# Kernel optimization log

Hardware: AMD Instinct MI355X
Metric: run time of the kernel (lower is better)

## Reference

```python
import math
import jax, jax.numpy as jnp
from jax import lax


D_MODEL = 1024
BATCH = 2
SEQ = 16384
DEPTH = 2

HEAD_DIM = 64
GRID_W = 64
QBLOCK = 128
ROPE_THETA = 10000.0
RMS_EPS = 1e-6
A_Q_HEADS = 8
A_KV_HEADS = 2
B_GROUPS = ((128, 1), (512, 4), (2048, 16))
B_HEADS_PER_GROUP = 4
C_HEADS = 16
NA_ROWS = 8
NA_COLS = 16
MLP_HIDDEN = 4 * D_MODEL

N_EVEN = (DEPTH + 1) // 2
N_ODD = DEPTH // 2
A_Q_W = A_Q_HEADS * HEAD_DIM
A_KV_W = A_KV_HEADS * HEAD_DIM
B_W = len(B_GROUPS) * B_HEADS_PER_GROUP * HEAD_DIM
AB_IN = A_Q_W + 2 * A_KV_W + 3 * B_W
AB_OUT = A_Q_W + B_HEADS_PER_GROUP * HEAD_DIM
C_W = C_HEADS * HEAD_DIM
C_IN = 3 * C_W


def rms_norm(x, g):
    xf = x.astype(jnp.float32)
    y = xf * lax.rsqrt(jnp.mean(xf * xf, axis=-1, keepdims=True) + RMS_EPS)
    return (y * g.astype(jnp.float32)).astype(x.dtype)


def rope_cos_sin(pos, dim):
    inv_freq = ROPE_THETA ** (-jnp.arange(0, dim, 2, dtype=jnp.float32) / dim)
    ang = pos.astype(jnp.float32)[:, None] * inv_freq[None, :]
    return jnp.cos(ang), jnp.sin(ang)


def apply_rope(x, cos, sin):
    xf = x.astype(jnp.float32)
    x1, x2 = jnp.split(xf, 2, axis=-1)
    return jnp.concatenate([x1 * cos - x2 * sin, x2 * cos + x1 * sin], axis=-1).astype(x.dtype)


def apply_axial_rope(x, row_cs, col_cs):
    half = x.shape[-1] // 2
    return jnp.concatenate([apply_rope(x[..., :half], *row_cs),
                            apply_rope(x[..., half:], *col_cs)], axis=-1)


def dense_gqa_attention(q, k, v):
    b, hkv, g, s, dh = q.shape
    nb = s // QBLOCK
    scale = 1.0 / math.sqrt(dh)
    qb = jnp.moveaxis(q.reshape(b, hkv, g, nb, QBLOCK, dh), 3, 0)

    def one_block(q_blk):
        sc = jnp.einsum('bkgqd,bksd->bkgqs', q_blk, k, preferred_element_type=jnp.float32) * scale
        p = jax.nn.softmax(sc, axis=-1)
        return jnp.einsum('bkgqs,bksd->bkgqd', p.astype(v.dtype), v)

    o = lax.map(one_block, qb)
    return jnp.moveaxis(o, 0, 3).reshape(b, hkv * g, s, dh)


def gathered_attention(q, k, v, idx, extra, score_mod):
    b, h, s, dh = q.shape
    nk = idx.shape[-1]
    nb = s // QBLOCK
    scale = 1.0 / math.sqrt(dh)
    qb = jnp.moveaxis(q.reshape(b, h, nb, QBLOCK, dh), 2, 0)
    ib = idx.reshape(nb, QBLOCK, nk)
    eb = extra.reshape(nb, QBLOCK, nk)

    def one_block(args):
        q_blk, i_blk, e_blk = args
        kg = jnp.take(k, i_blk, axis=2)
        vg = jnp.take(v, i_blk, axis=2)
        sc = jnp.einsum('bhqd,bhqkd->bhqk', q_blk, kg, preferred_element_type=jnp.float32) * scale
        sc = score_mod(sc, e_blk)
        m = jnp.max(sc, axis=-1, keepdims=True)
        p = jnp.exp(sc - m)
        l = jnp.sum(p, axis=-1, keepdims=True)
        o = jnp.einsum('bhqk,bhqkd->bhqd', (p / l).astype(vg.dtype), vg)
        return o, (m + jnp.log(l))[..., 0]

    o, lse = lax.map(one_block, (qb, ib, eb))
    o = jnp.moveaxis(o, 0, 2).reshape(b, h, s, dh)
    lse = jnp.moveaxis(lse, 0, 2).reshape(b, h, s)
    return o, lse


def dilated_indices(s, window, dilation):
    half = window // (2 * dilation)
    off = dilation * jnp.arange(-half, half + 1, dtype=jnp.int32)
    pos = jnp.arange(s, dtype=jnp.int32)[:, None] + off[None, :]
    valid = (pos >= 0) & (pos < s)
    return jnp.clip(pos, 0, s - 1), valid


def neighbourhood_indices(s):
    rows = s // GRID_W
    wh = min(NA_ROWS, rows)
    t = jnp.arange(s, dtype=jnp.int32)
    r, c = t // GRID_W, t % GRID_W
    rs = jnp.clip(r - wh // 2, 0, rows - wh)
    cs = jnp.clip(c - NA_COLS // 2, 0, GRID_W - NA_COLS)
    kr = rs[:, None] + jnp.arange(wh, dtype=jnp.int32)[None, :]
    kc = cs[:, None] + jnp.arange(NA_COLS, dtype=jnp.int32)[None, :]
    idx = (kr[:, :, None] * GRID_W + kc[:, None, :]).reshape(s, wh * NA_COLS)
    dr = kr - r[:, None] + (NA_ROWS - 1)
    dc = kc - c[:, None] + (NA_COLS - 1)
    bidx = (dr[:, :, None] * (2 * NA_COLS - 1) + dc[:, None, :]).reshape(s, wh * NA_COLS)
    return idx, bidx


def mask_mod(sc, valid):
    return jnp.where(valid[None, None], sc, -jnp.inf)


def mixer_ab(h, w_in, w_out, q_gain, k_gain):
    b, s, _ = h.shape
    proj = h @ w_in
    p1 = A_Q_W
    p2 = p1 + A_KV_W
    p3 = p2 + A_KV_W
    p4 = p3 + B_W
    p5 = p4 + B_W
    qa, ka, va, qb, kb, vb = jnp.split(proj, [p1, p2, p3, p4, p5], axis=-1)
    t = jnp.arange(s, dtype=jnp.int32)

    grp = A_Q_HEADS // A_KV_HEADS
    qa = qa.reshape(b, s, A_KV_HEADS, grp, HEAD_DIM).transpose(0, 2, 3, 1, 4)
    ka = ka.reshape(b, s, A_KV_HEADS, HEAD_DIM).transpose(0, 2, 1, 3)
    va = va.reshape(b, s, A_KV_HEADS, HEAD_DIM).transpose(0, 2, 1, 3)
    row_cs = rope_cos_sin(t // GRID_W, HEAD_DIM // 2)
    col_cs = rope_cos_sin(t % GRID_W, HEAD_DIM // 2)
    qa = apply_axial_rope(rms_norm(qa, q_gain), row_cs, col_cs)
    ka = apply_axial_rope(rms_norm(ka, k_gain), row_cs, col_cs)
    oa = dense_gqa_attention(qa, ka, va)

    n_g = len(B_GROUPS)

    def heads(z):
        return z.reshape(b, s, n_g, B_HEADS_PER_GROUP, HEAD_DIM).transpose(2, 0, 3, 1, 4)

    cs1 = rope_cos_sin(t, HEAD_DIM)
    qb = apply_rope(heads(qb), *cs1)
    kb = apply_rope(heads(kb), *cs1)
    vb = heads(vb)
    outs, lses = [], []
    for gi, (window, dil) in enumerate(B_GROUPS):
        idx, valid = dilated_indices(s, window, dil)
        o_g, lse_g = gathered_attention(qb[gi], kb[gi], vb[gi], idx, valid, mask_mod)
        outs.append(o_g.astype(jnp.float32))
        lses.append(lse_g)
    wts = jax.nn.softmax(jnp.stack(lses, axis=0), axis=0)
    ob = jnp.sum(wts[..., None] * jnp.stack(outs, axis=0), axis=0).astype(h.dtype)

    o = jnp.concatenate([oa, ob], axis=1)
    return o.transpose(0, 2, 1, 3).reshape(b, s, AB_OUT) @ w_out


def mixer_c(h, w_in, w_out, rpb):
    b, s, _ = h.shape
    q, k, v = jnp.split(h @ w_in, 3, axis=-1)
    q, k, v = [z.reshape(b, s, C_HEADS, HEAD_DIM).transpose(0, 2, 1, 3) for z in (q, k, v)]
    idx, bidx = neighbourhood_indices(s)
    table = rpb.reshape(C_HEADS, -1).astype(jnp.float32)
    o, _ = gathered_attention(q, k, v, idx, bidx, lambda sc, e: sc + table[:, e][None])
    return o.transpose(0, 2, 1, 3).reshape(b, s, C_W) @ w_out


def sq_relu_mlp(h, w_up, w_down):
    return jnp.square(jax.nn.relu(h @ w_up)) @ w_down


def sandwich(x, mod, g_pre, g_post, fn):
    shift, scale, gate = jnp.split(mod[:, None, :], 3, axis=-1)
    h = rms_norm(x, g_pre) * (1 + scale) + shift
    return x + gate * rms_norm(fn(h), g_post)


def setup_inputs(seed: int = 0) -> dict:
    key = jax.random.key(seed)
    ks = jax.random.split(key, 14)
    D = D_MODEL

    def normal(k, shape, std):
        return jax.random.normal(k, shape, jnp.float32) * std

    return {
        'x': normal(ks[0], (BATCH, SEQ, D), 1.0),
        'c': normal(ks[1], (BATCH, D), 1.0),
        'ada_w': normal(ks[2], (DEPTH, 2, D, 3 * D), D ** -0.5),
        'ada_b': normal(ks[3], (DEPTH, 2, 3 * D), 0.02),
        'norm_g': 1.0 + normal(ks[4], (DEPTH, 4, D), 0.1),
        'ab_w_in': normal(ks[5], (N_EVEN, D, AB_IN), D ** -0.5),
        'ab_w_out': normal(ks[6], (N_EVEN, AB_OUT, D), AB_OUT ** -0.5),
        'a_q_gain': 1.0 + normal(ks[7], (N_EVEN, HEAD_DIM), 0.1),
        'a_k_gain': 1.0 + normal(ks[8], (N_EVEN, HEAD_DIM), 0.1),
        'c_w_in': normal(ks[9], (N_ODD, D, C_IN), D ** -0.5),
        'c_w_out': normal(ks[10], (N_ODD, C_W, D), C_W ** -0.5),
        'c_rpb': normal(ks[11], (N_ODD, C_HEADS, 2 * NA_ROWS - 1, 2 * NA_COLS - 1), 0.1),
        'mlp_w_up': normal(ks[12], (DEPTH, D, MLP_HIDDEN), D ** -0.5),
        'mlp_w_down': normal(ks[13], (DEPTH, MLP_HIDDEN, D), MLP_HIDDEN ** -0.5),
    }


def reference(x, c, ada_w, ada_b, norm_g, ab_w_in, ab_w_out, a_q_gain, a_k_gain,
              c_w_in, c_w_out, c_rpb, mlp_w_up, mlp_w_down):
    cond = jax.nn.silu(c)
    for layer in range(DEPTH):
        mod_mix = cond @ ada_w[layer, 0] + ada_b[layer, 0]
        mod_mlp = cond @ ada_w[layer, 1] + ada_b[layer, 1]
        i = layer // 2
        if layer % 2 == 0:
            mix = functools_partial_ab(ab_w_in[i], ab_w_out[i], a_q_gain[i], a_k_gain[i])
        else:
            mix = functools_partial_c(c_w_in[i], c_w_out[i], c_rpb[i])
        x = sandwich(x, mod_mix, norm_g[layer, 0], norm_g[layer, 1], mix)
        x = sandwich(x, mod_mlp, norm_g[layer, 2], norm_g[layer, 3],
                     lambda h, wu=mlp_w_up[layer], wd=mlp_w_down[layer]: sq_relu_mlp(h, wu, wd))
    return x


def functools_partial_ab(w_in, w_out, q_gain, k_gain):
    return lambda h: mixer_ab(h, w_in, w_out, q_gain, k_gain)


def functools_partial_c(w_in, w_out, rpb):
    return lambda h: mixer_c(h, w_in, w_out, rpb)
```

## Files before the change

kernel.hip:

```cpp
#include <hip/hip_runtime.h>
#include <hip/hip_cooperative_groups.h>
#include <cstdio>
#include <cstdint>
namespace cg = cooperative_groups;
namespace pg8 {
#define PG8_LAS __attribute__((address_space(3)))
typedef unsigned short bf16_t;
typedef short bf16x8 __attribute__((ext_vector_type(8)));
typedef float f32x4 __attribute__((ext_vector_type(4)));
typedef unsigned u32x4 __attribute__((ext_vector_type(4)));
constexpr int BM = 256, BK = 64, HALF = 128, HTB = HALF * BK * 2  , STAGE_BYTES = 8 * HTB, NXCD = 8, WGM = 8;

__host__ __device__ __forceinline__ int lds_byte(int r, int c) { const int st = (r >> 4) * 2 + (c >> 5), rr = r & 15, cc = c & 31, ob = rr * 64 + cc * 2; return st * 1024 + (ob ^ (((ob >> 9) & 1) << 5)); }
__host__ __device__ __forceinline__ void stage_rc(int b, int& R, int& C) { const int st = b / 1024, sb = b % 1024, swz = sb ^ (((sb >> 9) & 1) << 5); R = (st >> 1) * 16 + swz / 64; C = (st & 1) * 32 + (swz % 64) / 2; }
__host__ __device__ __forceinline__ int perm32(int rho) { const int n = rho >> 4, i = rho & 15; return 8 * (i >> 2) + 4 * n + (i & 3); }

struct Unit { int pm, pn; };
struct Gemm { const bf16_t* A; const bf16_t* Bt; int M, N, K; };

struct StaticOrder {
    int nM, nN, nwg, G, c;
    __host__ __device__ void init(int M, int N, int G_, int c_) { nM = M / BM; nN = N / BM; nwg = nM * nN; G = G_; c = c_; }
    __host__ __device__ bool next(int i, Unit& u) const {
        const long L = (long)i * G + c; if (L >= nwg) return false;
// ... 175 lines not shown
            PG8_LDA(At, 0, 1); PG8_STAGE(PG8_SA(0, 0), a2, voffA);
            PG8_BAR; PG8_WAIT_L(0); PG8_MMA(1, 0, At, B0); PG8_BAR; PG8_SCHED;
            PG8_STAGE(PG8_SB(0, 1), b2 + hstep, voffB);
            PG8_WAIT_V(6); PG8_BAR; PG8_MMA(1, 1, At, B1); PG8_BAR;
            PG8_LDB(B0, 1, 0); PG8_SCHED; PG8_LDA(At, 1, 0); PG8_STAGE(PG8_SA(0, 1), a2 + hstep, voffA);
            PG8_WAIT_L(8); PG8_BAR; PG8_WAIT_L(0); PG8_MMA(0, 0, At, B0); PG8_BAR; PG8_SCHED;
            PG8_LDB(B1, 1, 1); PG8_STAGE(PG8_SB(1, 0), b3, voffB);
            PG8_BAR; PG8_WAIT_L(0); PG8_MMA(0, 1, At, B1); PG8_BAR;
            PG8_LDA(At, 1, 1); PG8_STAGE(PG8_SA(1, 0), a3, voffA);
            PG8_BAR; PG8_WAIT_L(0); PG8_MMA(1, 0, At, B0); PG8_BAR; PG8_SCHED;
            PG8_STAGE(PG8_SB(1, 1), b3 + hstep, voffB);
            PG8_WAIT_V(6); PG8_BAR; PG8_MMA(1, 1, At, B1); PG8_BAR;
            }
        }
        if constexpr (ALIGN_EPI) { if (wr == 0) PG8_BAR; }
        if constexpr (!Epi::AFTER_DRAIN) { E(acc, cur, wr, wc, fr, fq); S.done(cur); }
        if (!has_next) break;
#pragma unroll
        for (int a = 0; a < 2; ++a)
#pragma unroll
            for (int b = 0; b < 2; ++b)
#pragma unroll
                for (int m = 0; m < 4; ++m)
#pragma unroll
                    for (int n = 0; n < 2; ++n) acc[a][b][m][n] = (f32x4){0.f, 0.f, 0.f, 0.f};
        cur = nxt; cA = nA; cB = nB; ++ui;
        if constexpr (ALIGN_EPI) { if (wr == 1) PG8_BAR; }
    }
    PG8_WAIT_V(0);
    if constexpr (!ALIGN_EPI) { if (wr == 0) PG8_BAR; }
    PG8_BAR;
    if constexpr (Epi::AFTER_DRAIN) { E.fused(acc, cur, wr, wc, fr, fq, lds, wid, lane); S.done(cur); }
#undef PG8_SA
#undef PG8_SB
#undef PG8_STAGE
#undef PG8_LDA
#undef PG8_LDB
#undef PG8_MMA
#undef PG8_WAIT_V
#undef PG8_WAIT_L
#undef PG8_BAR
#undef PG8_SCHED
}
}

#ifndef MK_SINGLE
#define MK_SINGLE 1
#endif
#define LAS __attribute__((address_space(3)))
typedef unsigned short bf16;
typedef short v8s __attribute__((ext_vector_type(8)));
typedef short v4s __attribute__((ext_vector_type(4)));
typedef float v16f __attribute__((ext_vector_type(16)));
typedef float v4f __attribute__((ext_vector_type(4)));
typedef float v2f __attribute__((ext_vector_type(2)));
typedef unsigned v4u __attribute__((ext_vector_type(4)));
typedef unsigned v2u __attribute__((ext_vector_type(2)));
constexpr int BATCH = 2, SEQ = 16384, DM = 1024, MROWS = BATCH * SEQ, FF = 4096, PROJ_W = 3072;
constexpr float RMS_EPS = 1e-6f;
constexpr float LOG2E = 1.4426950408889634f;
constexpr float QSCALE = 0.125f * LOG2E;
constexpr size_t MiB = 1u << 20;
constexpr size_t WS_MOD = 0, WS_TA = 128 * 1024, WS_BAR = 256 * 1024, WS_TB = 1 * MiB;
constexpr size_t WS_WABIN = 6 * MiB, WS_WABOUT = 12 * MiB, WS_WCIN = 14 * MiB, WS_WCOUT = 20 * MiB, WS_WUP = 22 * MiB, WS_WDN = 38 * MiB;
constexpr size_t WS_H = 56 * MiB, WS_PROJ = 120 * MiB, WS_HID = 120 * MiB, WS_YMIX = 120 * MiB, WS_ATT = 376 * MiB, WS_OB = 56 * MiB  , WS_LSE = 104 * MiB, WS_YMLP = 376 * MiB, WS_XB = 440 * MiB  , WS_END = 504 * MiB;
constexpr int LDS_BYTES = 131072 + 8192;
constexpr int NPHASE = 20;

struct Args { const float* in[14]; float* out; unsigned char* ws; int ph_lo, ph_hi; };

__device__ __forceinline__ float wave_sum(float v) {
    v += __int_as_float(__builtin_amdgcn_update_dpp(0, __float_as_int(v), 0xB1, 0xF, 0xF, true));
    v += __int_as_float(__builtin_amdgcn_update_dpp(0, __float_as_int(v), 0x4E, 0xF, 0xF, true));
    v += __int_as_float(__builtin_amdgcn_update_dpp(0, __float_as_int(v), 0x141, 0xF, 0xF, true));
    v += __int_as_float(__builtin_amdgcn_update_dpp(0, __float_as_int(v), 0x140, 0xF, 0xF, true));
    const float r0 = __int_as_float(__builtin_amdgcn_readlane(__float_as_int(v), 0)), r1 = __int_as_float(__builtin_amdgcn_readlane(__float_as_int(v), 16));
    const float r2 = __int_as_float(__builtin_amdgcn_readlane(__float_as_int(v), 32)), r3 = __int_as_float(__builtin_amdgcn_readlane(__float_as_int(v), 48));
    return (r0 + r1) + (r2 + r3);
}
__device__ __forceinline__ unsigned cvtpk(float lo, float hi) { typedef __bf16 bf16x2_t __attribute__((ext_vector_type(2))); v2f v = {lo, hi}; bf16x2_t b = __builtin_convertvector(v, bf16x2_t); return __builtin_bit_cast(unsigned, b); }
__device__ __forceinline__ float bf2f(bf16 v) { return __uint_as_float(((unsigned)v) << 16); }
__device__ __forceinline__ bf16 f2bf(float f) { return (bf16)(cvtpk(f, 0.f) & 0xffffu); }

struct P0Item { const float* W; bf16* WT; int K, N, item; bool hperm; };
__device__ __forceinline__ void p0_load(const P0Item& I, float (&wv)[32], int lane) {
    const int nblk = I.N / 32, kb = I.item / nblk, nb = I.item % nblk, k0 = 64 * kb, n0 = 32 * nb;
#pragma unroll
    for (int i = 0; i < 32; ++i) { const int kk = 2 * i + (lane >> 5); wv[i] = I.W[(size_t)(k0 + kk) * I.N + n0 + (lane & 31)]; }
}
__device__ __forceinline__ void p0_finish(const P0Item& I, const float (&wv)[32], LAS float* scr, int lane) {
    const int nblk = I.N / 32, kb = I.item / nblk, nb = I.item % nblk, k0 = 64 * kb, n0 = 32 * nb;
#pragma unroll
    for (int i = 0; i < 32; ++i) { const int kk = 2 * i + (lane >> 5); scr[kk * 33 + (lane & 31)] = wv[i]; }
    asm volatile("s_waitcnt lgkmcnt(0)" ::: "memory");
    const int c = lane & 7;
#pragma unroll
    for (int j = 0; j < 4; ++j) { const int n = (lane >> 3) + 8 * j; const LAS float* sp = scr + (8 * c) * 33 + n;
        v4u o; o.x = cvtpk(sp[0 * 33], sp[1 * 33]); o.y = cvtpk(sp[2 * 33], sp[3 * 33]); o.z = cvtpk(sp[4 * 33], sp[5 * 33]); o.w = cvtpk(sp[6 * 33], sp[7 * 33]);
        int nd = n0 + n; if (I.hperm) nd = (nd & ~255) | ((nd & 32) << 2) | ((nd & 192) >> 1) | (nd & 31);
        *(v4u*)(I.WT + (size_t)nd * I.K + k0 + 8 * c) = o; }
    asm volatile("s_waitcnt lgkmcnt(0)" ::: "memory");
}
__device__ __forceinline__ v2f sincos_red(float ang) {
    const float n = rintf(ang * 0.15915494309189535f);
    float r = fmaf(-n, 6.2831854820251465f, ang);
    r = fmaf(-n, -1.7484556000744883e-07f, r);
    const float fr = r * 0.15915494309189535f;
    v2f o; o.x = __builtin_amdgcn_cosf(fr); o.y = __builtin_amdgcn_sinf(fr); return o;
}
__device__ __forceinline__ void phase_prologue(const Args& a, LAS unsigned char* lds, int tid, int lane, int wave, int G) {
    LAS float* cond = (LAS float*)lds;
    LAS float* red = (LAS float*)(lds + 8192);
    const float* c = a.in[1];
    for (int i = tid; i < 2048; i += 512) { const float v = c[i]; cond[i] = v / (1.f + __expf(-v)); }
    __syncthreads();
    const float* adaw = a.in[2]; const float* adab = a.in[3]; float* mod = (float*)(a.ws + WS_MOD);
    for (int it = blockIdx.x; it < 384; it += G) {
        const int lj = it / 96, n0 = (it % 96) * 32, kg = tid >> 5, cn = tid & 31;
        const float* W = adaw + (size_t)lj * 1024 * 3072 + n0 + cn;
        float a0 = 0.f, a1 = 0.f;
#pragma unroll 32
        for (int k = kg; k < 1024; k += 16) { const float wv = W[(size_t)k * 3072]; a0 += cond[k] * wv; a1 += cond[1024 + k] * wv; }
        red[(kg * 32 + cn) * 2] = a0; red[(kg * 32 + cn) * 2 + 1] = a1;
        __syncthreads();
        if (tid < 64) { const int cn2 = tid & 31, b = tid >> 5; float s = 0.f;
#pragma unroll
            for (int g = 0; g < 16; ++g) s += red[(g * 32 + cn2) * 2 + b];
            mod[((size_t)lj * 2 + b) * 3072 + n0 + cn2] = s + adab[lj * 3072 + n0 + cn2]; }
        __syncthreads();
    }
    v2f* TA = (v2f*)(a.ws + WS_TA); v2f* TB = (v2f*)(a.ws + WS_TB);
    const int gt = blockIdx.x * 512 + tid, NT_ = G * 512;
    for (int i = gt; i < 256 * 16; i += NT_) { const int pos = i >> 4, f = i & 15; const float inv = exp2f(-(float)(2 * f) * (13.287712379549449f / 32.f)); TA[i] = sincos_red((float)pos * inv); }
    for (int i = gt; i < SEQ * 32; i += NT_) { const int pos = i >> 5, f = i & 31; const float inv = exp2f(-(float)(2 * f) * (13.287712379549449f / 64.f)); TB[i] = sincos_red((float)pos * inv); }
    LAS float* scrA = (LAS float*)(lds + wave * 16896);
    LAS float* scrB = scrA + 64 * 33;
    const int gw = blockIdx.x * 8 + wave, NGW = G * 8;
    constexpr int I_ABIN = 16 * 96, I_ABOUT = 12 * 32, I_CIN = 16 * 96, I_COUT = 16 * 32, I_UP = 16 * 128, I_DN = 64 * 32;
    constexpr int NITEMS = I_ABIN + I_ABOUT + I_CIN + I_COUT + 2 * I_UP + 2 * I_DN;
#define P0_DECODE(it_, I_) do { int r_ = (it_); \
        if (r_ < I_ABIN) { I_ = P0Item{a.in[5], (bf16*)(a.ws + WS_WABIN), 1024, 3072, r_, true}; } \
        else if ((r_ -= I_ABIN) < I_ABOUT) { I_ = P0Item{a.in[6], (bf16*)(a.ws + WS_WABOUT), 768, 1024, r_, false}; } \
        else if ((r_ -= I_ABOUT) < I_CIN) { I_ = P0Item{a.in[9], (bf16*)(a.ws + WS_WCIN), 1024, 3072, r_, false}; } \
        else if ((r_ -= I_CIN) < I_COUT) { I_ = P0Item{a.in[10], (bf16*)(a.ws + WS_WCOUT), 1024, 1024, r_, false}; } \
        else if ((r_ -= I_COUT) < 2 * I_UP) { const int l_ = r_ / I_UP; I_ = P0Item{a.in[12] + (size_t)l_ * 1024 * 4096, (bf16*)(a.ws + WS_WUP + (size_t)l_ * 8 * MiB), 1024, 4096, r_ % I_UP, false}; } \
        else { r_ -= 2 * I_UP; const int l_ = r_ / I_DN; I_ = P0Item{a.in[13] + (size_t)l_ * 4096 * 1024, (bf16*)(a.ws + WS_WDN + (size_t)l_ * 8 * MiB), 4096, 1024, r_ % I_DN, false}; } } while (0)
    for (int it = gw; it < NITEMS; it += 2 * NGW) {
        P0Item IA, IB; float wa[32], wb[32];
        const bool hasB = it + NGW < NITEMS;
        P0_DECODE(it, IA); p0_load(IA, wa, lane);
        if (hasB) { P0_DECODE(it + NGW, IB); p0_load(IB, wb, lane); }
        p0_finish(IA, wa, scrA, lane);
        if (hasB) p0_finish(IB, wb, scrB, lane);
    }
#undef P0_DECODE
}

template <bool XIN16, bool XOUT16>
__device__ __forceinline__ void rows_phase(const void* xin_, void* xout_, const bf16* Y, const float* gpost, const float* gmod,
                                           bf16* H, const float* gpre, const float* nmod, int gw, int NGW, int lane) {
    constexpr int R = 4;
    for (int m0 = gw; m0 < MROWS; m0 += R * NGW) {
        v4f x[R][4]; v2u yr[R][4];
#pragma unroll
        for (int r = 0; r < R; ++r) { const size_t m = (size_t)(m0 + r * NGW);
#pragma unroll
            for (int j = 0; j < 4; ++j) {
                if (XIN16) { const v2u xr = ((const v2u*)((const bf16*)xin_ + m * DM))[lane + 64 * j];
                    x[r][j].x = __uint_as_float(xr.x << 16); x[r][j].y = __uint_as_float(xr.x & 0xffff0000u); x[r][j].z = __uint_as_float(xr.y << 16); x[r][j].w = __uint_as_float(xr.y & 0xffff0000u); }
                else x[r][j] = ((const v4f*)((const float*)xin_ + m * DM))[lane + 64 * j];
                if (Y) yr[r][j] = ((const v2u*)(Y + m * DM))[lane + 64 * j]; } }
        int bcur = m0 / SEQ;
        v4f gg[4], gp[4], sh[4];
#define ROWS_PARAMS(b_) do { _Pragma("unroll") for (int j = 0; j < 4; ++j) { const int col = 4 * (lane + 64 * j); \
            if (Y) gg[j] = *(const v4f*)(gmod + (b_) * 3072 + 2048 + col) * *(const v4f*)(gpost + col); \
            if (H) { gp[j] = *(const v4f*)(gpre + col) * (*(const v4f*)(nmod + (b_) * 3072 + 1024 + col) + 1.0f); sh[j] = *(const v4f*)(nmod + (b_) * 3072 + col); } } } while (0)
        ROWS_PARAMS(bcur);
#pragma unroll
        for (int r = 0; r < R; ++r) { const int m = m0 + r * NGW; const int b = m / SEQ;
            if (b != bcur) { bcur = b; ROWS_PARAMS(bcur); }
            if (Y) {
                v4f y[4]; float ss = 0.f;
#pragma unroll
                for (int j = 0; j < 4; ++j) { y[j].x = __uint_as_float(yr[r][j].x << 16); y[j].y = __uint_as_float(yr[r][j].x & 0xffff0000u); y[j].z = __uint_as_float(yr[r][j].y << 16); y[j].w = __uint_as_float(yr[r][j].y & 0xffff0000u);
                    ss += (y[j].x * y[j].x + y[j].y * y[j].y) + (y[j].z * y[j].z + y[j].w * y[j].w); }
                const float rstd = 1.0f / sqrtf(wave_sum(ss) * (1.f / DM) + RMS_EPS);
#pragma unroll
                for (int j = 0; j < 4; ++j) { x[r][j] = x[r][j] + gg[j] * (y[j] * rstd);
                    if (XOUT16) { v2u o; o.x = cvtpk(x[r][j].x, x[r][j].y); o.y = cvtpk(x[r][j].z, x[r][j].w); ((v2u*)((bf16*)xout_ + (size_t)m * DM))[lane + 64 * j] = o; }
                    else ((v4f*)((float*)xout_ + (size_t)m * DM))[lane + 64 * j] = x[r][j]; }
            }
            if (H) {
                float ss = 0.f;
#pragma unroll
                for (int j = 0; j < 4; ++j) ss += (x[r][j].x * x[r][j].x + x[r][j].y * x[r][j].y) + (x[r][j].z * x[r][j].z + x[r][j].w * x[r][j].w);
                const float rstd = 1.0f / sqrtf(wave_sum(ss) * (1.f / DM) + RMS_EPS);
#pragma unroll
                for (int j = 0; j < 4; ++j) { const v4f hv = x[r][j] * rstd * gp[j] + sh[j]; v2u o; o.x = cvtpk(hv.x, hv.y); o.y = cvtpk(hv.z, hv.w);
                    ((v2u*)(H + (size_t)m * DM))[lane + 64 * j] = o; }
            }
        }
#undef ROWS_PARAMS
    }
}

__device__ __forceinline__ void combine_phase(const Args& a, int gw, int NGW, int lane) {
    const bf16* OB = (const bf16*)(a.ws + WS_OB); const float* LSE = (const float*)(a.ws + WS_LSE); bf16* ATT = (bf16*)(a.ws + WS_ATT);
    const int j = lane >> 4;
    constexpr int R = 4;
    for (int m0 = gw; m0 < MROWS; m0 += R * NGW) {
        float l[R][3]; v2u ov[R][3];
#pragma unroll
        for (int r = 0; r < R; ++r) { const size_t m = (size_t)(m0 + r * NGW);
#pragma unroll
            for (int g = 0; g < 3; ++g) { l[r][g] = LSE[(size_t)g * MROWS * 4 + m * 4 + j]; ov[r][g] = *(const v2u*)(OB + (size_t)g * MROWS * 256 + m * 256 + 4 * lane); } }
#pragma unroll
        for (int r = 0; r < R; ++r) { const size_t m = (size_t)(m0 + r * NGW);
            const float mx = fmaxf(l[r][0], fmaxf(l[r][1], l[r][2]));
            float w[3]; float s_ = 0.f;
#pragma unroll
            for (int g = 0; g < 3; ++g) { w[g] = __builtin_amdgcn_exp2f(l[r][g] - mx); s_ += w[g]; }
            const float inv = 1.0f / s_;
            float acc[4] = {0.f, 0.f, 0.f, 0.f};
#pragma unroll
            for (int g = 0; g < 3; ++g) { const float wg = w[g] * inv;
                acc[0] += wg * __uint_as_float(ov[r][g].x << 16); acc[1] += wg * __uint_as_float(ov[r][g].x & 0xffff0000u);
                acc[2] += wg * __uint_as_float(ov[r][g].y << 16); acc[3] += wg * __uint_as_float(ov[r][g].y & 0xffff0000u); }
            v2u o; o.x = cvtpk(acc[0], acc[1]); o.y = cvtpk(acc[2], acc[3]);
            *(v2u*)(ATT + m * 768 + 512 + 4 * lane) = o; }
    }
}

constexpr int ARS = 144, ATILE = 64 * ARS, ABUF = 2 * ATILE;
struct AUnit {
    const bf16* Q; const bf16* K; const bf16* V; int pitch;
    int q_base, q_stride, k_base, k_stride, k_idx0, k_len, nt;
    bf16* O; int o_pitch; float* lse;
    int r0, kr0; const float* rpb;
// ... 264 lines not shown
    const int wlo = ra - 4 < 0 ? 0 : (ra - 4 > 248 ? 248 : ra - 4), whi = (ra - 3 < 0 ? 0 : (ra - 3 > 248 ? 248 : ra - 3)) + 8;
    GLOADP(0, 0);
    if (U.nt > 1) GLOADP(1, 1);
    __syncthreads();
    for (int i = tid; i < 465 + 128 + 64; i += 512) { const int k = i - 64; bias[k] = (k >= 0 && k < 465) ? U.rpb[k] * LOG2E : (k >= 465 + 64 ? -INFINITY : 0.f); }
    LWRITEP(0, 0);
    if (U.nt > 2) GLOADP(2, 0);
    if (U.nt > 1) LWRITEP(1, 1);
    v16f o0, o1, pen;
#pragma unroll
    for (int i = 0; i < 16; ++i) { o0[i] = 0.f; o1[i] = 0.f; const int kc = kc0 + 8 * h + 16 * (i >> 3) + (i & 7); pen[i] = ((unsigned)(kc - ncs) < 16u) ? 0.f : -INFINITY; }
    const int bbase = 15 - nc + kc0 + 8 * h;
    float m_run = 0.f, l_run = 0.f; bool started = false;
    v16f penm;
#pragma unroll
    for (int i = 0; i < 16; ++i) penm[i] = pen[i];
    int bcur = 0;
    for (int t0 = 0; t0 < U.nt; t0 += 2) {
#pragma unroll
      for (int u_ = 0; u_ < 2; ++u_) {
        const int t = t0 + u_;
        if (t < U.nt) {
        __syncthreads();
        if (t + 3 < U.nt) GLOADP(t + 3, u_ ^ 1);
        const int bnext = bcur == 2 ? 0 : bcur + 1, bnn = bnext == 2 ? 0 : bnext + 1;
        const int kr = U.kr0 + t;
        if (kr >= wlo && kr < whi) {
            const LAS unsigned char* kt = lds + bcur * ABUF + koff; const LAS unsigned char* vt = lds + bcur * ABUF + ATILE + voff;
            v16f p = penm;
#pragma unroll
            for (int d0 = 0; d0 < 4; ++d0) { const v8s k0 = *(const LAS v8s*)(kt + d0 * 32); p = MFMA32(k0, qr[d0], p); }
            const bool rowok = (kr >= nrs) && (kr < nrs + 8);
            int dr = kr - nr + 7; dr = dr < 0 ? 0 : (dr > 14 ? 14 : dr);
            const LAS float* brow = rowok ? bias + dr * 31 + bbase : bias + 465 + 64;
#pragma unroll
            for (int i = 0; i < 16; ++i) p[i] = fmaf(p[i], QSCALE, brow[16 * (i >> 3) + (i & 7)]);
            float ma = max3f(p[0], p[1], p[2]), mb = max3f(p[3], p[4], p[5]);
            ma = max3f(ma, p[6], p[7]); mb = max3f(mb, p[8], p[9]); ma = max3f(ma, p[10], p[11]); mb = max3f(mb, p[12], p[13]); ma = max3f(ma, p[14], p[15]);
            const float mx = half_max(fmaxf(ma, mb));
            const bool need = started ? (mx > 8.0f) : (mx > -INFINITY);
            if (__any(need)) {
                const float dl = need ? (started ? fmaxf(mx, 0.f) : mx) : 0.f;
                const float alpha = (need && started) ? __builtin_amdgcn_exp2f(-dl) : 1.0f;
                m_run += dl; started = started || need;
#pragma unroll
                for (int i = 0; i < 16; ++i) { p[i] -= dl; o0[i] *= alpha; o1[i] *= alpha; penm[i] = (pen[i] - m_run) * (1.0f / QSCALE); }
                l_run *= alpha;
            }
            float rs = 0.f;
#pragma unroll
            for (int i = 0; i < 16; ++i) { p[i] = __builtin_amdgcn_exp2f(p[i]); rs += p[i]; }
            l_run += rs;
#pragma unroll
            for (int s_ = 0; s_ < 2; ++s_) {
                v4u pw; pw.x = cvtpk(p[8 * s_], p[8 * s_ + 1]); pw.y = cvtpk(p[8 * s_ + 2], p[8 * s_ + 3]); pw.z = cvtpk(p[8 * s_ + 4], p[8 * s_ + 5]); pw.w = cvtpk(p[8 * s_ + 6], p[8 * s_ + 7]);
                const v8s pf = __builtin_bit_cast(v8s, pw);
                const LAS unsigned char* vp = vt + (16 * s_) * ARS;
                const v4s lo0 = vtr(vp), hi0 = vtr(vp + 4 * ARS), lo1 = vtr(vp + 64), hi1 = vtr(vp + 4 * ARS + 64);
                const v8s vf0 = __builtin_shufflevector(lo0, hi0, 0, 1, 2, 3, 4, 5, 6, 7), vf1 = __builtin_shufflevector(lo1, hi1, 0, 1, 2, 3, 4, 5, 6, 7);
                o0 = MFMA32(vf0, pf, o0); o1 = MFMA32(vf1, pf, o1);
            }
        }
        if (t + 2 < U.nt) LWRITEP(bnn, u_);
        bcur = bnext;
        }
      }
    }
#undef GLOADP
#undef LWRITEP
    l_run = half_sum(l_run);
    const float inv = 1.0f / l_run;
    bf16* orow = U.O + qtok * U.o_pitch;
    store_o_row(orow, o0, o1, inv, h);
}

__device__ __forceinline__ void attn_phase_l0(const Args& a, LAS unsigned char* lds, int vcu, int G) {
    const bf16* PROJ = (const bf16*)(a.ws + WS_PROJ); bf16* ATT = (bf16*)(a.ws + WS_ATT);
    bool fixedref;
    { const int ln = threadIdx.x & 63; float gq = fabsf(a.in[7][ln]), gk = fabsf(a.in[8][ln]);
#pragma unroll
      for (int o = 1; o < 64; o <<= 1) { gq = fmaxf(gq, __shfl_xor(gq, o)); gk = fmaxf(gk, __shfl_xor(gk, o)); }
      const float bound = 64.f * gq * gk * QSCALE * 1.02f;
      fixedref = __builtin_amdgcn_readfirstlane(bound < 60.f ? 1 : 0) != 0; }
    if (fixedref) {
      const int per = (512 + G - 1) / G;
      for (int i = 0; i < per; ++i) { const int u = vcu * per + i; if (u >= 512) break;
        const int bh = u >> 5, qb = u & 31, b = bh >> 3, hq = bh & 7, kvh = hq >> 2;
        const bf16* base = PROJ + (size_t)b * SEQ * PROJ_W;
        AUnit U; U.Q = base + hq * 64; U.K = base + 512 + kvh * 64; U.V = base + 640 + kvh * 64; U.pitch = PROJ_W;
        U.q_base = 512 * qb; U.q_stride = 1; U.k_base = 0; U.k_stride = 1; U.k_idx0 = 0; U.k_len = SEQ; U.nt = SEQ / 64;
        U.O = ATT + (size_t)b * SEQ * 768 + hq * 64; U.o_pitch = 768; U.lse = nullptr; U.r0 = 0; U.kr0 = 0; U.rpb = nullptr;
        attn_unit_dense64(lds, U); }
    } else {
      const int per = (1024 + G - 1) / G;
      for (int i = 0; i < per; ++i) { const int u = vcu * per + i; if (u >= 1024) break;
        const int bh = u >> 6, qb = u & 63, b = bh >> 3, hq = bh & 7, kvh = hq >> 2;
        const bf16* base = PROJ + (size_t)b * SEQ * PROJ_W;
        AUnit U; U.Q = base + hq * 64; U.K = base + 512 + kvh * 64; U.V = base + 640 + kvh * 64; U.pitch = PROJ_W;
        U.q_base = 256 * qb; U.q_stride = 1; U.k_base = 0; U.k_stride = 1; U.k_idx0 = 0; U.k_len = SEQ; U.nt = SEQ / 64;
        U.O = ATT + (size_t)b * SEQ * 768 + hq * 64; U.o_pitch = 768; U.lse = nullptr; U.r0 = 0; U.kr0 = 0; U.rpb = nullptr;
        attn_unit<0>(lds, U); } }
    { bf16* OB = (bf16*)(a.ws + WS_OB); float* LSE = (float*)(a.ws + WS_LSE);
      const int per = (1536 + G - 1) / G;
      for (int i = 0; i < per; ++i) { const int u = vcu * per + i; if (u >= 1536) break;
        const int uu = u & 63, bgj = u >> 6, j = bgj & 3, g = (bgj >> 2) % 3, b = bgj / 12;
        const int d = g == 0 ? 1 : (g == 1 ? 4 : 16), L = SEQ / d, nb = L / 256, r = uu / nb, i0 = (uu % nb) * 256;
        const bf16* base = PROJ + (size_t)b * SEQ * PROJ_W;
        AUnit U; U.Q = base + 768 + g * 256 + j * 64; U.K = base + 1536 + g * 256 + j * 64; U.V = base + 2304 + g * 256 + j * 64; U.pitch = PROJ_W;
        U.q_base = r + d * i0; U.q_stride = d; U.k_base = r; U.k_stride = d; U.k_idx0 = i0 - 64; U.k_len = L; U.nt = 6;
        U.O = OB + (size_t)g * MROWS * 256 + (size_t)b * SEQ * 256 + j * 64; U.o_pitch = 256; U.lse = LSE + (size_t)g * MROWS * 4 + (size_t)b * SEQ * 4 + j; U.r0 = 0; U.kr0 = 0; U.rpb = nullptr;
        attn_unit<1>(lds, U); } }
}
__device__ __forceinline__ void attn_phase_l1(const Args& a, LAS unsigned char* lds, int vcu, int G) {
    const bf16* PROJ = (const bf16*)(a.ws + WS_PROJ); bf16* ATT = (bf16*)(a.ws + WS_ATT);
    const int per = (2048 + G - 1) / G;
    for (int i = 0; i < per; ++i) { const int u = vcu * per + i; if (u >= 2048) break;
        const int bh = u >> 6, rb = u & 63, b = bh >> 4, hd = bh & 15;
        const bf16* base = PROJ + (size_t)b * SEQ * PROJ_W;
        AUnit U; U.Q = base + hd * 64; U.K = base + 1024 + hd * 64; U.V = base + 2048 + hd * 64; U.pitch = PROJ_W;
        const int r0 = 4 * rb, kr0 = r0 - 4 < 0 ? 0 : (r0 - 4 > 248 ? 248 : r0 - 4), rl = r0 - 1 > 248 ? 248 : r0 - 1;
        U.q_base = 256 * rb; U.q_stride = 1; U.k_base = 64 * kr0; U.k_stride = 1; U.k_idx0 = 0; U.k_len = SEQ; U.nt = (rl < 0 ? 0 : rl) + 8 - kr0;
        U.O = ATT + (size_t)b * SEQ * 1024 + hd * 64; U.o_pitch = 1024; U.lse = nullptr; U.r0 = r0; U.kr0 = kr0; U.rpb = a.in[11] + hd * 465;
        attn_unit_na(lds, U); }
}

#define XB_TMO      128
#define XB_XCNT(j)  (256  + 64 * (j))
#define XB_XSUB(j)  (1280 + 64 * (j))
#define XB_XGEN(j)  (2304 + 64 * (j))
#define XB_TOP      3328
#define XB_TOPGEN   3392
#define XCD_BAR_WORDS 3456
#define XB_SPIN_CAP (1u << 22)

__device__ __forceinline__ unsigned xb_ld(unsigned* p)              { return __hip_atomic_load(p, __ATOMIC_RELAXED, __HIP_MEMORY_SCOPE_AGENT); }
__device__ __forceinline__ unsigned xb_add(unsigned* p, unsigned v) { return __hip_atomic_fetch_add(p, v, __ATOMIC_RELAXED, __HIP_MEMORY_SCOPE_AGENT); }
__device__ __forceinline__ unsigned xb_xcc_id() { return (unsigned)__builtin_amdgcn_s_getreg((3 << 11) | 20) & 0xFu; }
#define XB_SPIN(cond, bar) do { unsigned _sp = 0; while (cond) { __builtin_amdgcn_s_sleep(1); \
    if ((++_sp & 255u) == 0u) { if (xb_ld(&(bar)[XB_TMO])) break; if (_sp > XB_SPIN_CAP) { atomicAdd(&(bar)[XB_TMO], 1u); break; } } } } while (0)

struct XcdBarrier {
    unsigned* bar; unsigned x;
    volatile LAS unsigned* st;
};

__device__ __forceinline__ XcdBarrier xcd_barrier_post(unsigned* bar, volatile LAS unsigned* st) {
    XcdBarrier b; b.bar = bar; b.x = xb_xcc_id(); b.st = st;
    if (threadIdx.x == 0) (void)xb_add(&bar[XB_XCNT(b.x)], 1u);
    return b;
}
__device__ __forceinline__ void xcd_barrier_complete(unsigned* bar, unsigned x, unsigned& nloc, unsigned& nx) {
    const unsigned G = gridDim.x * gridDim.y * gridDim.z;
    unsigned sum, cnt, mine, sp = 0u;
    for (;;) {
        sum = 0u; cnt = 0u; mine = 0u;
#pragma unroll
        for (unsigned j = 0; j < 16; ++j) { const unsigned c = xb_ld(&bar[XB_XCNT(j)]); sum += c; cnt += (c > 0u) ? 1u : 0u; mine = (j == x) ? c : mine; }
        if (sum == G) break;
        __builtin_amdgcn_s_sleep(1);
        if ((++sp & 255u) == 0u) { if (xb_ld(&bar[XB_TMO])) break; if (sp > XB_SPIN_CAP) { atomicAdd(&bar[XB_TMO], 1u); break; } }
    }
    nloc = mine > 0u ? mine : 1u; nx = cnt > 0u ? cnt : 1u;
}

__device__ __forceinline__ void xcd_barrier(const XcdBarrier& b) {
    asm volatile("s_waitcnt vmcnt(0)" ::: "memory");
    __syncthreads();
    if (threadIdx.x == 0) {
        unsigned* bar = b.bar;
        __builtin_amdgcn_s_waitcnt(0);
        unsigned nloc = b.st[0], nx = b.st[1];
        if (nloc == 0u) { xcd_barrier_complete(bar, b.x, nloc, nx); b.st[0] = nloc; b.st[1] = nx; }
        const unsigned old = xb_add(&bar[XB_XSUB(b.x)], 1u);
        const unsigned gen = old / nloc;
        if (old + 1u == (gen + 1u) * nloc) {
            __builtin_amdgcn_fence(__ATOMIC_RELEASE, "agent");
            asm volatile("s_waitcnt vmcnt(0)" ::: "memory");
            const unsigned og = xb_add(&bar[XB_TOP], 1u);
            const unsigned tg = og / nx;
            if (og + 1u == (tg + 1u) * nx) xb_add(&bar[XB_TOPGEN], 1u);
            else XB_SPIN(xb_ld(&bar[XB_TOPGEN]) == tg, bar);
            __builtin_amdgcn_fence(__ATOMIC_ACQUIRE, "agent");
            xb_add(&bar[XB_XGEN(b.x)], 1u);
            asm volatile("s_waitcnt vmcnt(0)" ::: "memory");
        } else {
            XB_SPIN(xb_ld(&bar[XB_XGEN(b.x)]) == gen, bar);
            __builtin_amdgcn_fence(__ATOMIC_ACQUIRE, "agent");
            asm volatile("s_waitcnt vmcnt(0)" ::: "memory");
        }
    }
    __syncthreads();
}

__host__ __device__ __forceinline__ bool phase_empty(int ph) { return ph == 2 + 1 || ph == 2 + 9 + 1 || ph == 2 + 9 + 3; }
// ... 95 lines not shown
```

Measured before the change: 2.996 ms.

## Drop dual-item weight-transpose batching and run sparse B attention before dense A

Removes the paired-item prologue scheme, where each wave loaded two weight tiles into registers before transposing both through separate LDS scratch. Each wave now loads, transposes and stores one item at a time. The grouped/dilated B-attention units are moved ahead of the dense A-attention units inside the layer-0 attention phase. This looks like undoing an earlier latency-hiding attempt in the prologue plus a reordering of work within the phase. The cost is less memory-level parallelism in the transpose, in exchange for fewer registers and possibly better load balance in attention.

```diff
diff --git a/kernel.hip b/kernel.hip
--- a/kernel.hip
+++ b/kernel.hip
@@ -281,23 +281,20 @@
 __device__ __forceinline__ float bf2f(bf16 v) { return __uint_as_float(((unsigned)v) << 16); }
 __device__ __forceinline__ bf16 f2bf(float f) { return (bf16)(cvtpk(f, 0.f) & 0xffffu); }
 
-struct P0Item { const float* W; bf16* WT; int K, N, item; bool hperm; };
-__device__ __forceinline__ void p0_load(const P0Item& I, float (&wv)[32], int lane) {
-    const int nblk = I.N / 32, kb = I.item / nblk, nb = I.item % nblk, k0 = 64 * kb, n0 = 32 * nb;
-#pragma unroll
-    for (int i = 0; i < 32; ++i) { const int kk = 2 * i + (lane >> 5); wv[i] = I.W[(size_t)(k0 + kk) * I.N + n0 + (lane & 31)]; }
-}
-__device__ __forceinline__ void p0_finish(const P0Item& I, const float (&wv)[32], LAS float* scr, int lane) {
-    const int nblk = I.N / 32, kb = I.item / nblk, nb = I.item % nblk, k0 = 64 * kb, n0 = 32 * nb;
-#pragma unroll
-    for (int i = 0; i < 32; ++i) { const int kk = 2 * i + (lane >> 5); scr[kk * 33 + (lane & 31)] = wv[i]; }
+__device__ __forceinline__ void p0_transpose_item(const float* W, int K, int N, bf16* WT, LAS float* scr, int item, int lane, bool hperm = false) {
+    const int nblk = N / 32, kb = item / nblk, nb = item % nblk, k0 = 64 * kb, n0 = 32 * nb;
+    float wv_[32];
+#pragma unroll
+    for (int i = 0; i < 32; ++i) { const int kk = 2 * i + (lane >> 5); wv_[i] = W[(size_t)(k0 + kk) * N + n0 + (lane & 31)]; }
+#pragma unroll
+    for (int i = 0; i < 32; ++i) { const int kk = 2 * i + (lane >> 5); scr[kk * 33 + (lane & 31)] = wv_[i]; }
     asm volatile("s_waitcnt lgkmcnt(0)" ::: "memory");
     const int c = lane & 7;
 #pragma unroll
-    for (int j = 0; j < 4; ++j) { const int n = (lane >> 3) + 8 * j; const LAS float* sp = scr + (8 * c) * 33 + n;
-        v4u o; o.x = cvtpk(sp[0 * 33], sp[1 * 33]); o.y = cvtpk(sp[2 * 33], sp[3 * 33]); o.z = cvtpk(sp[4 * 33], sp[5 * 33]); o.w = cvtpk(sp[6 * 33], sp[7 * 33]);
-        int nd = n0 + n; if (I.hperm) nd = (nd & ~255) | ((nd & 32) << 2) | ((nd & 192) >> 1) | (nd & 31);
-        *(v4u*)(I.WT + (size_t)nd * I.K + k0 + 8 * c) = o; }
+    for (int j = 0; j < 4; ++j) { const int n = (lane >> 3) + 8 * j; const LAS float* s = scr + (8 * c) * 33 + n;
+        v4u o; o.x = cvtpk(s[0 * 33], s[1 * 33]); o.y = cvtpk(s[2 * 33], s[3 * 33]); o.z = cvtpk(s[4 * 33], s[5 * 33]); o.w = cvtpk(s[6 * 33], s[7 * 33]);
+        int nd = n0 + n; if (hperm) nd = (nd & ~255) | ((nd & 32) << 2) | ((nd & 192) >> 1) | (nd & 31);
+        *(v4u*)(WT + (size_t)nd * K + k0 + 8 * c) = o; }
     asm volatile("s_waitcnt lgkmcnt(0)" ::: "memory");
 }
 __device__ __forceinline__ v2f sincos_red(float ang) {
@@ -332,27 +329,19 @@
     const int gt = blockIdx.x * 512 + tid, NT_ = G * 512;
     for (int i = gt; i < 256 * 16; i += NT_) { const int pos = i >> 4, f = i & 15; const float inv = exp2f(-(float)(2 * f) * (13.287712379549449f / 32.f)); TA[i] = sincos_red((float)pos * inv); }
     for (int i = gt; i < SEQ * 32; i += NT_) { const int pos = i >> 5, f = i & 31; const float inv = exp2f(-(float)(2 * f) * (13.287712379549449f / 64.f)); TB[i] = sincos_red((float)pos * inv); }
-    LAS float* scrA = (LAS float*)(lds + wave * 16896);
-    LAS float* scrB = scrA + 64 * 33;
+    LAS float* scr = (LAS float*)(lds + wave * 16384);
     const int gw = blockIdx.x * 8 + wave, NGW = G * 8;
     constexpr int I_ABIN = 16 * 96, I_ABOUT = 12 * 32, I_CIN = 16 * 96, I_COUT = 16 * 32, I_UP = 16 * 128, I_DN = 64 * 32;
     constexpr int NITEMS = I_ABIN + I_ABOUT + I_CIN + I_COUT + 2 * I_UP + 2 * I_DN;
-#define P0_DECODE(it_, I_) do { int r_ = (it_); \
-        if (r_ < I_ABIN) { I_ = P0Item{a.in[5], (bf16*)(a.ws + WS_WABIN), 1024, 3072, r_, true}; } \
-        else if ((r_ -= I_ABIN) < I_ABOUT) { I_ = P0Item{a.in[6], (bf16*)(a.ws + WS_WABOUT), 768, 1024, r_, false}; } \
-        else if ((r_ -= I_ABOUT) < I_CIN) { I_ = P0Item{a.in[9], (bf16*)(a.ws + WS_WCIN), 1024, 3072, r_, false}; } \
-        else if ((r_ -= I_CIN) < I_COUT) { I_ = P0Item{a.in[10], (bf16*)(a.ws + WS_WCOUT), 1024, 1024, r_, false}; } \
-        else if ((r_ -= I_COUT) < 2 * I_UP) { const int l_ = r_ / I_UP; I_ = P0Item{a.in[12] + (size_t)l_ * 1024 * 4096, (bf16*)(a.ws + WS_WUP + (size_t)l_ * 8 * MiB), 1024, 4096, r_ % I_UP, false}; } \
-        else { r_ -= 2 * I_UP; const int l_ = r_ / I_DN; I_ = P0Item{a.in[13] + (size_t)l_ * 4096 * 1024, (bf16*)(a.ws + WS_WDN + (size_t)l_ * 8 * MiB), 4096, 1024, r_ % I_DN, false}; } } while (0)
-    for (int it = gw; it < NITEMS; it += 2 * NGW) {
-        P0Item IA, IB; float wa[32], wb[32];
-        const bool hasB = it + NGW < NITEMS;
-        P0_DECODE(it, IA); p0_load(IA, wa, lane);
-        if (hasB) { P0_DECODE(it + NGW, IB); p0_load(IB, wb, lane); }
-        p0_finish(IA, wa, scrA, lane);
-        if (hasB) p0_finish(IB, wb, scrB, lane);
-    }
-#undef P0_DECODE
+    for (int it = gw; it < NITEMS; it += NGW) {
+        int r = it;
+        if (r < I_ABIN) { p0_transpose_item(a.in[5], 1024, 3072, (bf16*)(a.ws + WS_WABIN), scr, r, lane, true); continue; } r -= I_ABIN;
+        if (r < I_ABOUT) { p0_transpose_item(a.in[6], 768, 1024, (bf16*)(a.ws + WS_WABOUT), scr, r, lane); continue; } r -= I_ABOUT;
+        if (r < I_CIN) { p0_transpose_item(a.in[9], 1024, 3072, (bf16*)(a.ws + WS_WCIN), scr, r, lane); continue; } r -= I_CIN;
+        if (r < I_COUT) { p0_transpose_item(a.in[10], 1024, 1024, (bf16*)(a.ws + WS_WCOUT), scr, r, lane); continue; } r -= I_COUT;
+        if (r < 2 * I_UP) { const int l = r / I_UP; p0_transpose_item(a.in[12] + (size_t)l * 1024 * 4096, 1024, 4096, (bf16*)(a.ws + WS_WUP + (size_t)l * 8 * MiB), scr, r % I_UP, lane); continue; } r -= 2 * I_UP;
+        { const int l = r / I_DN; p0_transpose_item(a.in[13] + (size_t)l * 4096 * 1024, 4096, 1024, (bf16*)(a.ws + WS_WDN + (size_t)l * 8 * MiB), scr, r % I_DN, lane); }
+    }
 }
 
 template <bool XIN16, bool XOUT16>
@@ -783,6 +772,16 @@
       for (int o = 1; o < 64; o <<= 1) { gq = fmaxf(gq, __shfl_xor(gq, o)); gk = fmaxf(gk, __shfl_xor(gk, o)); }
       const float bound = 64.f * gq * gk * QSCALE * 1.02f;
       fixedref = __builtin_amdgcn_readfirstlane(bound < 60.f ? 1 : 0) != 0; }
+    { bf16* OB = (bf16*)(a.ws + WS_OB); float* LSE = (float*)(a.ws + WS_LSE);
+      const int per = (1536 + G - 1) / G;
+      for (int i = 0; i < per; ++i) { const int u = vcu * per + i; if (u >= 1536) break;
+        const int uu = u & 63, bgj = u >> 6, j = bgj & 3, g = (bgj >> 2) % 3, b = bgj / 12;
+        const int d = g == 0 ? 1 : (g == 1 ? 4 : 16), L = SEQ / d, nb = L / 256, r = uu / nb, i0 = (uu % nb) * 256;
+        const bf16* base = PROJ + (size_t)b * SEQ * PROJ_W;
+        AUnit U; U.Q = base + 768 + g * 256 + j * 64; U.K = base + 1536 + g * 256 + j * 64; U.V = base + 2304 + g * 256 + j * 64; U.pitch = PROJ_W;
+        U.q_base = r + d * i0; U.q_stride = d; U.k_base = r; U.k_stride = d; U.k_idx0 = i0 - 64; U.k_len = L; U.nt = 6;
+        U.O = OB + (size_t)g * MROWS * 256 + (size_t)b * SEQ * 256 + j * 64; U.o_pitch = 256; U.lse = LSE + (size_t)g * MROWS * 4 + (size_t)b * SEQ * 4 + j; U.r0 = 0; U.kr0 = 0; U.rpb = nullptr;
+        attn_unit<1>(lds, U); } }
     if (fixedref) {
       const int per = (512 + G - 1) / G;
       for (int i = 0; i < per; ++i) { const int u = vcu * per + i; if (u >= 512) break;
@@ -801,16 +800,6 @@
         U.q_base = 256 * qb; U.q_stride = 1; U.k_base = 0; U.k_stride = 1; U.k_idx0 = 0; U.k_len = SEQ; U.nt = SEQ / 64;
         U.O = ATT + (size_t)b * SEQ * 768 + hq * 64; U.o_pitch = 768; U.lse = nullptr; U.r0 = 0; U.kr0 = 0; U.rpb = nullptr;
         attn_unit<0>(lds, U); } }
-    { bf16* OB = (bf16*)(a.ws + WS_OB); float* LSE = (float*)(a.ws + WS_LSE);
-      const int per = (1536 + G - 1) / G;
-      for (int i = 0; i < per; ++i) { const int u = vcu * per + i; if (u >= 1536) break;
-        const int uu = u & 63, bgj = u >> 6, j = bgj & 3, g = (bgj >> 2) % 3, b = bgj / 12;
-        const int d = g == 0 ? 1 : (g == 1 ? 4 : 16), L = SEQ / d, nb = L / 256, r = uu / nb, i0 = (uu % nb) * 256;
-        const bf16* base = PROJ + (size_t)b * SEQ * PROJ_W;
-        AUnit U; U.Q = base + 768 + g * 256 + j * 64; U.K = base + 1536 + g * 256 + j * 64; U.V = base + 2304 + g * 256 + j * 64; U.pitch = PROJ_W;
-        U.q_base = r + d * i0; U.q_stride = d; U.k_base = r; U.k_stride = d; U.k_idx0 = i0 - 64; U.k_len = L; U.nt = 6;
-        U.O = OB + (size_t)g * MROWS * 256 + (size_t)b * SEQ * 256 + j * 64; U.o_pitch = 256; U.lse = LSE + (size_t)g * MROWS * 4 + (size_t)b * SEQ * 4 + j; U.r0 = 0; U.kr0 = 0; U.rpb = nullptr;
-        attn_unit<1>(lds, U); } }
 }
 __device__ __forceinline__ void attn_phase_l1(const Args& a, LAS unsigned char* lds, int vcu, int G) {
     const bf16* PROJ = (const bf16*)(a.ws + WS_PROJ); bf16* ATT = (bf16*)(a.ws + WS_ATT);
```

Measured after the change: 2.972 ms (median of 2 runs). No clear change (-0.8%).
